# Kernel tuning notes

Measured on AMD Instinct MI355X. Metric: run time of the kernel, lower is better.

The kernel has to match this reference:

```python
"""Hybrid decoder trunk: DEPTH layers of a Hymba-style parallel-head-group block.

Per layer (pre-RMSNorm everywhere, Conformer macaron channel mixing):
  x = x + 0.5 * SwiGLU_1(RMSNorm(x))
  h = RMSNorm(x); z = h @ W_in (one combined projection, columns partitioned)
  y = concat[ gMLP chunked causal spatial gating (4 groups x 128),
              LongNet dilated sliding-window attention (6 heads x 128,
                QK-norm + partial rotary, 3 (window, dilation) branches merged
                by their softmax denominators),
              GLA chunked gated linear attention (6 heads, dk=64, dv=128) ]
  x = x + y @ W_out
  x = x + 0.5 * SwiGLU_2(RMSNorm(x))
Input x: (BATCH, SEQ, D_MODEL) float32. Output: (BATCH, SEQ, D_MODEL).
All token mixers are causal.
"""
import jax, jax.numpy as jnp
from jax import lax
import numpy as np

D_MODEL = 2048
BATCH = 4
SEQ = 8192
DEPTH = 4

HEAD_DIM = 128
D_MIX = D_MODEL
D_FF = 256 * ((8 * D_MODEL // 3 + 255) // 256)
EPS = 1e-6

SG_WIDTH = D_MIX // 4
SG_GROUPS = SG_WIDTH // HEAD_DIM
SG_CHUNK = 128

ATT_WIDTH = 3 * D_MIX // 8
ATT_HEADS = ATT_WIDTH // HEAD_DIM
DILATED_PAIRS = ((128, 1), (512, 4), (2048, 16))
ROPE_THETA = 500000.0
ROPE_DIMS = HEAD_DIM // 4

GLA_WIDTH = D_MIX - SG_WIDTH - ATT_WIDTH
GLA_HEADS = GLA_WIDTH // HEAD_DIM
GLA_DV = HEAD_DIM
GLA_DK = GLA_DV // 2
GLA_CHUNK = 64
GLA_GATE_RANK = 16
GLA_GATE_NORMALIZER = 16.0

SPLIT_SIZES = (SG_WIDTH, SG_WIDTH,
               ATT_WIDTH, ATT_WIDTH, ATT_WIDTH,
               GLA_HEADS * GLA_DK, GLA_HEADS * GLA_DK,
               GLA_WIDTH, GLA_WIDTH,
               GLA_GATE_RANK)
N_IN = sum(SPLIT_SIZES)


def rms_norm(x, g):
    xf = x.astype(jnp.float32)
    y = xf * lax.rsqrt(jnp.mean(xf * xf, axis=-1, keepdims=True) + EPS)
    return (y * g).astype(x.dtype)


def swiglu(h, w_gate, w_up, w_down):
    return (jax.nn.silu(h @ w_gate) * (h @ w_up)) @ w_down


def rope_tables(seq_len):
    pos = jnp.arange(seq_len, dtype=jnp.float32)
    inv_freq = ROPE_THETA ** (-jnp.arange(0, ROPE_DIMS, 2, dtype=jnp.float32) / ROPE_DIMS)
    ang = pos[:, None] * inv_freq[None, :]
    return jnp.cos(ang), jnp.sin(ang)


def apply_partial_rope(t, cos, sin):
    r = ROPE_DIMS // 2
    c = cos[None, :, None, :]
    s = sin[None, :, None, :]
    t1, t2, rest = t[..., :r], t[..., r:2 * r], t[..., 2 * r:]
    return jnp.concatenate([t1 * c - t2 * s, t2 * c + t1 * s, rest], axis=-1)


def spatial_gating(u, v, norm_g, w_s, b_s):
    """gMLP spatial gating unit in causal chunks: u * (W_s v + b).
    u, v: (B, S, SG_WIDTH); w_s: (G, T, T); b_s: (G, T)."""
    B, S, _ = u.shape
    u = jax.nn.gelu(u)
    v = jax.nn.gelu(v)
    v = rms_norm(v.reshape(B, S, SG_GROUPS, HEAD_DIM), norm_g.reshape(SG_GROUPS, HEAD_DIM))
    v = v.reshape(B, S // SG_CHUNK, SG_CHUNK, SG_GROUPS, HEAD_DIM)
    causal = jnp.tril(jnp.ones((SG_CHUNK, SG_CHUNK), dtype=bool))
    w = jnp.where(causal[None], w_s, 0.0)
    sv = jnp.einsum('gts,bnsgc->bntgc', w, v) + b_s.T[:, :, None]
    return u * sv.reshape(B, S, SG_WIDTH)


def dilated_branch(q, k, v, window, dil):
    """Causal dilated sliding window: query t attends to t - j*dil, j = 0..window/dil.
    Keys gathered by stride (residue classes mod dil), then banded blocks.
    q, k, v: (B, S, H, D) float32. Returns normalised output (B, S, H, D) and lse (B, S, H)."""
    B, S, H, D = q.shape
    W = window // dil
    span = dil * W
    L = -(-S // span) * span
    nb = L // span

    def to_blocks(t):
        t = jnp.pad(t, ((0, 0), (0, L - S), (0, 0), (0, 0)))
        t = t.reshape(B, L // dil, dil, H, D).transpose(0, 2, 1, 3, 4)
        return t.reshape(B, dil, nb, W, H, D)

    def with_prev(t):
        prev = jnp.pad(t, ((0, 0), (0, 0), (1, 0), (0, 0), (0, 0), (0, 0)))[:, :, :-1]
        return jnp.concatenate([prev, t], axis=3)

    qb = to_blocks(q)
    kk = with_prev(to_blocks(k))
    vv = with_prev(to_blocks(v))
    s = jnp.einsum('brnqhd,brnkhd->brnhqk', qb, kk, preferred_element_type=jnp.float32)
    qi = jnp.arange(W)[:, None]
    kj = jnp.arange(2 * W)[None, :]
    dist = qi + W - kj
    band = (dist >= 0) & (dist <= W)
    blk = jnp.arange(nb)[:, None, None]
    valid = band[None] & ((blk > 0) | (kj[None] >= W))
    s = jnp.where(valid[None, None, :, None], s, -jnp.inf)
    m = jnp.max(s, axis=-1, keepdims=True)
    p = jnp.exp(s - m)
    l = jnp.sum(p, axis=-1, keepdims=True)
    o = jnp.einsum('brnhqk,brnkhd->brnqhd', p / l, vv)
    lse = (m + jnp.log(l))[..., 0]
    o = o.reshape(B, dil, L // dil, H, D).transpose(0, 2, 1, 3, 4).reshape(B, L, H, D)[:, :S]
    lse = lse.transpose(0, 1, 2, 4, 3).reshape(B, dil, L // dil, H)
    lse = lse.transpose(0, 2, 1, 3).reshape(B, L, H)[:, :S]
    return o, lse


def dilated_attention(q, k, v, q_gain, k_gain, cos, sin):
    """LongNet mixture of dilated attentions with QK-norm and partial rotary."""
    B, S, _ = q.shape
    shp = (B, S, ATT_HEADS, HEAD_DIM)
    q = apply_partial_rope(rms_norm(q.reshape(shp).astype(jnp.float32), q_gain), cos, sin) * HEAD_DIM ** -0.5
    k = apply_partial_rope(rms_norm(k.reshape(shp).astype(jnp.float32), k_gain), cos, sin)
    v = v.reshape(shp).astype(jnp.float32)
    outs, lses = [], []
    for window, dil in DILATED_PAIRS:
        o, lse = dilated_branch(q, k, v, window, dil)
        outs.append(o)
        lses.append(lse)
    wts = jax.nn.softmax(jnp.stack(lses, axis=0), axis=0)
    o = jnp.einsum('gbsh,gbshd->bshd', wts, jnp.stack(outs, axis=0))
    return o.reshape(B, S, ATT_WIDTH)


def gated_linear_attention(q, k, v, g, r, w_gate, b_gate, out_g):
    """GLA: S_t = diag(a_t) S_{t-1} + k_t^T v_t, o_t = q_t S_t, chunked form.
    a_t = sigmoid(r_t W_gate + b)^(1/16) with r_t the rank-16 projection."""
    B, S, _ = q.shape
    H, dk, dv, C = GLA_HEADS, GLA_DK, GLA_DV, GLA_CHUNK
    nc = S // C
    f32 = jnp.float32
    q = q.astype(f32).reshape(B, nc, C, H, dk) * dk ** -0.5
    k = k.astype(f32).reshape(B, nc, C, H, dk)
    v = v.astype(f32).reshape(B, nc, C, H, dv)
    log_a = jax.nn.log_sigmoid((r @ w_gate + b_gate).astype(f32)) / GLA_GATE_NORMALIZER
    b = jnp.cumsum(log_a.reshape(B, nc, C, H, dk), axis=2)
    q_dec = q * jnp.exp(b)
    A = jnp.einsum('bnihk,bnjhk->bnhij', q_dec, k * jnp.exp(-b))
    causal = jnp.tril(jnp.ones((C, C), dtype=bool))
    A = jnp.where(causal, A, 0.0)
    o = jnp.einsum('bnhij,bnjhv->bnihv', A, v)
    b_last = b[:, :, -1]
    U = jnp.einsum('bnjhk,bnjhv->nbhkv', k * jnp.exp(b_last[:, :, None] - b), v)
    decay = jnp.exp(b_last).transpose(1, 0, 2, 3)

    def step(state, inp):
        dec, u = inp
        return dec[..., None] * state + u, state

    _, states = lax.scan(step, jnp.zeros((B, H, dk, dv), f32), (decay, U))
    o = o + jnp.einsum('bnihk,nbhkv->bnihv', q_dec, states)
    o = rms_norm(o.reshape(B, S, H, dv), out_g) * jax.nn.silu(g.astype(f32).reshape(B, S, H, dv))
    return o.reshape(B, S, GLA_WIDTH)


def hybrid_mixer(h, w_in, sg_norm, sg_w, sg_b, q_norm, k_norm,
                 gla_w_gate, gla_b_gate, gla_out_norm, w_out, cos, sin):
    z = h @ w_in
    (a_u, a_v, b_q, b_k, b_v, c_q, c_k, c_v, c_g, c_r) = jnp.split(
        z, np.cumsum(SPLIT_SIZES)[:-1], axis=-1)
    ya = spatial_gating(a_u, a_v, sg_norm, sg_w, sg_b)
    yb = dilated_attention(b_q, b_k, b_v, q_norm, k_norm, cos, sin)
    yc = gated_linear_attention(c_q, c_k, c_v, c_g, c_r, gla_w_gate, gla_b_gate, gla_out_norm)
    y = jnp.concatenate([ya, yb.astype(h.dtype), yc.astype(h.dtype)], axis=-1)
    return y @ w_out


def setup_inputs(seed: int = 0) -> dict:
    key = jax.random.key(seed)
    ks = jax.random.split(key, 17)
    f32 = jnp.float32

    def nrm(k, shape, scale):
        return jax.random.normal(k, shape, f32) * scale

    def gain(k, shape):
        return 1.0 + 0.02 * jax.random.normal(k, shape, f32)

    return {
        "x": nrm(ks[0], (BATCH, SEQ, D_MODEL), 1.0),
        "ffn_norm": gain(ks[1], (DEPTH, 2, D_MODEL)),
        "ffn_w_gate": nrm(ks[2], (DEPTH, 2, D_MODEL, D_FF), D_MODEL ** -0.5),
        "ffn_w_up": nrm(ks[3], (DEPTH, 2, D_MODEL, D_FF), D_MODEL ** -0.5),
        "ffn_w_down": nrm(ks[4], (DEPTH, 2, D_FF, D_MODEL), D_FF ** -0.5),
        "mix_norm": gain(ks[5], (DEPTH, D_MODEL)),
        "w_in": nrm(ks[6], (DEPTH, D_MODEL, N_IN), D_MODEL ** -0.5),
        "sg_norm": gain(ks[7], (DEPTH, SG_WIDTH)),
        "sg_w": nrm(ks[8], (DEPTH, SG_GROUPS, SG_CHUNK, SG_CHUNK), SG_CHUNK ** -0.5),
        "sg_b": gain(ks[9], (DEPTH, SG_GROUPS, SG_CHUNK)),
        "q_norm": gain(ks[10], (DEPTH, HEAD_DIM)),
        "k_norm": gain(ks[11], (DEPTH, HEAD_DIM)),
        "gla_w_gate": nrm(ks[12], (DEPTH, GLA_GATE_RANK, GLA_HEADS * GLA_DK), GLA_GATE_RANK ** -0.5),
        "gla_b_gate": nrm(ks[13], (DEPTH, GLA_HEADS * GLA_DK), 0.1),
        "gla_out_norm": gain(ks[14], (DEPTH, GLA_DV)),
        "w_out": nrm(ks[15], (DEPTH, D_MIX, D_MODEL), D_MIX ** -0.5),
    }


def reference(x, ffn_norm, ffn_w_gate, ffn_w_up, ffn_w_down, mix_norm, w_in,
              sg_norm, sg_w, sg_b, q_norm, k_norm, gla_w_gate, gla_b_gate,
              gla_out_norm, w_out):
    cos, sin = rope_tables(x.shape[1])
    for l in range(DEPTH):
        x = x + 0.5 * swiglu(rms_norm(x, ffn_norm[l, 0]), ffn_w_gate[l, 0], ffn_w_up[l, 0], ffn_w_down[l, 0])
        x = x + hybrid_mixer(rms_norm(x, mix_norm[l]), w_in[l], sg_norm[l], sg_w[l], sg_b[l],
                             q_norm[l], k_norm[l], gla_w_gate[l], gla_b_gate[l],
                             gla_out_norm[l], w_out[l], cos, sin)
        x = x + 0.5 * swiglu(rms_norm(x, ffn_norm[l, 1]), ffn_w_gate[l, 1], ffn_w_up[l, 1], ffn_w_down[l, 1])
    return x
```

## Files before the change

### kernel.hip

```cpp
#include <hip/hip_runtime.h>
#include <cstdio>
#include <cstdint>
#include <cmath>
namespace pg8 {
#define PG8_LAS __attribute__((address_space(3)))
typedef unsigned short bf16_t;
typedef short bf16x8 __attribute__((ext_vector_type(8)));
typedef float f32x4 __attribute__((ext_vector_type(4)));
typedef unsigned u32x4 __attribute__((ext_vector_type(4)));
constexpr int BM = 256, BK = 64, HALF = 128, HTB = HALF * BK * 2  , STAGE_BYTES = 8 * HTB, NXCD = 8, WGM = 8;

__host__ __device__ __forceinline__ int lds_byte(int r, int c) { const int st = (r >> 4) * 2 + (c >> 5), rr = r & 15, cc = c & 31, ob = rr * 64 + cc * 2; return st * 1024 + (ob ^ (((ob >> 9) & 1) << 5)); }
__host__ __device__ __forceinline__ void stage_rc(int b, int& R, int& C) { const int st = b / 1024, sb = b % 1024, swz = sb ^ (((sb >> 9) & 1) << 5); R = (st >> 1) * 16 + swz / 64; C = (st & 1) * 32 + (swz % 64) / 2; }
__host__ __device__ __forceinline__ int perm32(int rho) { const int n = rho >> 4, i = rho & 15; return 8 * (i >> 2) + 4 * n + (i & 3); }

struct Unit { int pm, pn; };
struct Gemm { const bf16_t* A; const bf16_t* Bt; int M, N, K; };

struct StaticOrder {
    int nM, nN, nwg, G, c;
    __host__ __device__ void init(int M, int N, int G_, int c_) { nM = M / BM; nN = N / BM; nwg = nM * nN; G = G_; c = c_; }
    __host__ __device__ bool next(int i, Unit& u) const {
        const long L = (long)i * G + c; if (L >= nwg) return false;
        int wgid = (int)L; { const int q = nwg / NXCD, r = nwg % NXCD, xcd = wgid % NXCD, off = wgid / NXCD; wgid = (xcd < r ? xcd * (q + 1) : r * (q + 1) + (xcd - r) * q) + off; }
// ... 121 lines not shown
#undef PG8_MMA
#undef PG8_WAIT_V
#undef PG8_WAIT_L
#undef PG8_BAR
#undef PG8_SCHED
}
}
namespace pg8 {
struct EpiSwiGLU {
    static constexpr bool PERM = true, AFTER_DRAIN = false;
    bf16_t* O; int ldc;
    __device__ __forceinline__ void operator()(const f32x4 (&acc)[2][2][4][2], const Unit& u, int wr, int wc, int fr, int fq) const {
        const int row0 = u.pm * BM + wr * 64 + fr, col0 = u.pn * HALF + wc * 32 + 8 * fq;
#pragma unroll
        for (int ai = 0; ai < 2; ++ai)
#pragma unroll
            for (int m = 0; m < 4; ++m) { bf16_t* rowp = O + (size_t)(row0 + ai * HALF + m * 16) * ldc + col0;
                float h[8];
#pragma unroll
                for (int n = 0; n < 2; ++n)
#pragma unroll
                    for (int j = 0; j < 4; ++j) { const float g = acc[ai][0][m][n][j], up = acc[ai][1][m][n][j];
                        h[4 * n + j] = g * __builtin_amdgcn_rcpf(1.0f + __expf(-g)) * up; }
                u32x4 w; w.x = cvt_pk_bf16(h[0], h[1]); w.y = cvt_pk_bf16(h[2], h[3]); w.z = cvt_pk_bf16(h[4], h[5]); w.w = cvt_pk_bf16(h[6], h[7]);
                *(u32x4*)rowp = w; }
    }
};
struct EpiResid {
    static constexpr bool PERM = false, AFTER_DRAIN = false;
    const float* base; float* out; int ldc; float scale;
    __device__ __forceinline__ void operator()(const f32x4 (&acc)[2][2][4][2], const Unit& u, int wr, int wc, int fr, int fq) const {
        const int row0 = u.pm * BM + wr * 64 + fr, col0 = u.pn * BM + wc * 32 + 4 * fq;
#pragma unroll
        for (int ai = 0; ai < 2; ++ai)
#pragma unroll
            for (int m = 0; m < 4; ++m) { const size_t off = (size_t)(row0 + ai * HALF + m * 16) * ldc + col0;
                f32x4 bs[2][2];
#pragma unroll
                for (int bj = 0; bj < 2; ++bj)
#pragma unroll
                    for (int n = 0; n < 2; ++n) bs[bj][n] = *(const f32x4*)(base + off + bj * HALF + n * 16);
#pragma unroll
                for (int bj = 0; bj < 2; ++bj)
#pragma unroll
                    for (int n = 0; n < 2; ++n) *(f32x4*)(out + off + bj * HALF + n * 16) = bs[bj][n] + acc[ai][bj][m][n] * scale;
                asm volatile("" ::: "memory"); }
    }
};
struct EpiZ {
    static constexpr bool PERM = true, AFTER_DRAIN = false;
    bf16_t* Z; int ldz; float* R; int nz_tiles;
    __device__ __forceinline__ void operator()(const f32x4 (&acc)[2][2][4][2], const Unit& u, int wr, int wc, int fr, int fq) const {
        const int row0 = u.pm * BM + wr * 64 + fr;
        if (u.pn < nz_tiles) {
            const int col0 = u.pn * BM + wc * 32 + 8 * fq;
#pragma unroll
            for (int ai = 0; ai < 2; ++ai)
#pragma unroll
                for (int m = 0; m < 4; ++m) { bf16_t* rowp = Z + (size_t)(row0 + ai * HALF + m * 16) * ldz + col0;
#pragma unroll
                    for (int bj = 0; bj < 2; ++bj) { const f32x4 v0 = acc[ai][bj][m][0], v1 = acc[ai][bj][m][1];
                        u32x4 w; w.x = cvt_pk_bf16(v0[0], v0[1]); w.y = cvt_pk_bf16(v0[2], v0[3]); w.z = cvt_pk_bf16(v1[0], v1[1]); w.w = cvt_pk_bf16(v1[2], v1[3]);
                        *(u32x4*)(rowp + bj * HALF) = w; } }
        } else if (wc == 0 && fq < 2) {
#pragma unroll
            for (int ai = 0; ai < 2; ++ai)
#pragma unroll
                for (int m = 0; m < 4; ++m) { float* rp = R + (size_t)(row0 + ai * HALF + m * 16) * 16 + 8 * fq;
                    *(f32x4*)rp = acc[ai][0][m][0]; *(f32x4*)(rp + 4) = acc[ai][0][m][1]; }
        }
    }
};
}
constexpr int NWAVES = 8;
constexpr int BATCH = 4, SEQ = 8192, DM = 2048, DFF = 5632, DEPTH = 4;
constexpr int M = BATCH * SEQ;
constexpr int NIN = 5648, NZ = 5632, NINP = 5888;
constexpr int ZLD = NZ;
constexpr int ZC_AU = 0, ZC_AV = 512, ZC_BQ = 1024, ZC_BK = 1792, ZC_BV = 2560, ZC_CQ = 3328, ZC_CK = 3712, ZC_CV = 4096, ZC_CG = 4864;
// ... 246 lines not shown
        for (int e = 0; e < 8; ++e) v[e] = v[e] * rstd * gg[e];
        *(LAS v4u*)(VN + t * LD128 + ch * 16) = pack8(v);
    }
    __syncthreads();
    f32x4 acc[8];
#pragma unroll
    for (int ct = 0; ct < 8; ++ct) acc[ct] = (f32x4){0.f, 0.f, 0.f, 0.f};
    const int nks = (w >> 1) + 1;
#pragma unroll
    for (int ks = 0; ks < 4; ++ks) {
        if (ks < nks) {
            const bf16x8 af = lds_row8(WM + (16 * w + c16) * LD128 + (32 * ks + 8 * g4) * 2);
            const LAS unsigned char* vb = VN + (32 * ks + 8 * g4 + q4) * LD128 + (4 * p4) * 2;
#pragma unroll
            for (int ct = 0; ct < 8; ++ct) {
                const bf16x8 bfr = cat8(lds_tr4(vb + ct * 32), lds_tr4(vb + 4 * LD128 + ct * 32));
                acc[ct] = MFMA16(bfr, af, acc[ct]);
            }
        }
    }
    const int t = 16 * w + c16; const float bias = sgb[g * 128 + t];
    const bf16* up = z + (R0 + t) * ZLD + ZC_AU + 128 * g + 4 * g4;
    bf16* yp = y + (R0 + t) * DM + YC_A + 128 * g + 4 * g4;
#pragma unroll
    for (int ct = 0; ct < 8; ++ct) {
        const v2u uw = *(const v2u*)(up + 16 * ct);
        const float u0 = gelu_tanh(bflo(uw.x)), u1 = gelu_tanh(bfhi(uw.x)), u2 = gelu_tanh(bflo(uw.y)), u3 = gelu_tanh(bfhi(uw.y));
        v2u o; o.x = pk2(u0 * (acc[ct][0] + bias), u1 * (acc[ct][1] + bias)); o.y = pk2(u2 * (acc[ct][2] + bias), u3 * (acc[ct][3] + bias));
        *(v2u*)(yp + 16 * ct) = o;
    }
    __syncthreads();
}

__device__ __forceinline__ void attn_unit(LAS unsigned char* lds, const bf16* __restrict__ z, const float* __restrict__ qgain, const float* __restrict__ kgain,
                                          const float* __restrict__ ropec, const float* __restrict__ ropes, bf16* __restrict__ og, float* __restrict__ lse,
                                          int ua, int tid, int w, int lane) {
    const int gi = ua / 1536; int rem = ua - gi * 1536;
    const int dil = (gi == 0) ? 1 : (gi == 1) ? 4 : 16, nblk = 64 / dil;
    const int b = rem / 384; rem -= b * 384; const int h = rem >> 6; rem &= 63;
    const int r = rem / nblk, nb = rem - r * nblk;
    const size_t rowbase = (size_t)b * SEQ;
    const int c16 = lane & 15, g4 = lane >> 4, q4 = c16 >> 2, p4 = lane & 3;
    LAS unsigned char* KS = lds; LAS unsigned char* VS = lds + 256 * LD128;
#pragma unroll 2
    for (int it = 0; it < 8; ++it) {
        const int c = tid + 512 * it, row = c >> 4, ch = c & 15;
        const int si = 128 * (nb - 1) + row; const bool ok = si >= 0;
        const int t = ok ? si * dil + r : 0;
        const bf16* zr = z + (rowbase + t) * ZLD + 128 * h + 8 * ch;
        v4u kw = *(const v4u*)(zr + ZC_BK), vw = *(const v4u*)(zr + ZC_BV);
        if (!ok) { kw = (v4u){0u, 0u, 0u, 0u}; vw = kw; }
        float kf[8]; unpack8(kw, kf); float ss = 0.f;
#pragma unroll
        for (int e = 0; e < 8; ++e) ss += kf[e] * kf[e];
        ss += __shfl_xor(ss, 1); ss += __shfl_xor(ss, 2); ss += __shfl_xor(ss, 4); ss += __shfl_xor(ss, 8);
        const float rstd = rsqrtf(ss * (1.f / 128.f) + EPS);
        const f32x4 g0 = *(const f32x4*)(kgain + 8 * ch), g1 = *(const f32x4*)(kgain + 8 * ch + 4);
        const float gg[8] = {g0.x, g0.y, g0.z, g0.w, g1.x, g1.y, g1.z, g1.w};
#pragma unroll
        for (int e = 0; e < 8; ++e) kf[e] = kf[e] * rstd * gg[e];
        float pr[8];
#pragma unroll
        for (int e = 0; e < 8; ++e) pr[e] = __shfl_xor(kf[e], 2);
        if (ch < 4) {
            const float* cp = ropec + t * 16 + 8 * (ch & 1); const float* sp = ropes + t * 16 + 8 * (ch & 1);
            const f32x4 c0 = *(const f32x4*)cp, c1 = *(const f32x4*)(cp + 4), s0 = *(const f32x4*)sp, s1 = *(const f32x4*)(sp + 4);
            const float cc[8] = {c0.x, c0.y, c0.z, c0.w, c1.x, c1.y, c1.z, c1.w}, sn[8] = {s0.x, s0.y, s0.z, s0.w, s1.x, s1.y, s1.z, s1.w};
            const float sg = (ch < 2) ? -1.f : 1.f;
#pragma unroll
            for (int e = 0; e < 8; ++e) kf[e] = kf[e] * cc[e] + sg * pr[e] * sn[e];
        }
        *(LAS v4u*)(KS + row * LD128 + ch * 16) = pack8(kf);
        *(LAS v4u*)(VS + row * LD128 + ch * 16) = vw;
    }
    const int qi = 16 * w + c16; const int tq = (128 * nb + qi) * dil + r;
    bf16x8 qf[4];
    {
        const bf16* zq = z + (rowbase + tq) * ZLD + ZC_BQ + 128 * h + 8 * g4;
        float qv[4][8]; float ss = 0.f;
#pragma unroll
        for (int ks = 0; ks < 4; ++ks) { const v4u qw = *(const v4u*)(zq + 32 * ks); unpack8(qw, qv[ks]);
#pragma unroll
            for (int e = 0; e < 8; ++e) ss += qv[ks][e] * qv[ks][e]; }
        ss += __shfl_xor(ss, 16); ss += __shfl_xor(ss, 32);
        const float rstd = rsqrtf(ss * (1.f / 128.f) + EPS);
#pragma unroll
        for (int ks = 0; ks < 4; ++ks) { const float* gp = qgain + 32 * ks + 8 * g4; const f32x4 g0 = *(const f32x4*)gp, g1 = *(const f32x4*)(gp + 4);
            const float gg[8] = {g0.x, g0.y, g0.z, g0.w, g1.x, g1.y, g1.z, g1.w};
#pragma unroll
            for (int e = 0; e < 8; ++e) qv[ks][e] = qv[ks][e] * rstd * gg[e]; }
        {
            const float* cp = ropec + tq * 16 + 8 * (g4 & 1); const float* sp = ropes + tq * 16 + 8 * (g4 & 1);
            const f32x4 c0 = *(const f32x4*)cp, c1 = *(const f32x4*)(cp + 4), s0 = *(const f32x4*)sp, s1 = *(const f32x4*)(sp + 4);
            const float cc[8] = {c0.x, c0.y, c0.z, c0.w, c1.x, c1.y, c1.z, c1.w}, sn[8] = {s0.x, s0.y, s0.z, s0.w, s1.x, s1.y, s1.z, s1.w};
            const float sg = (g4 < 2) ? -1.f : 1.f;
#pragma unroll
            for (int e = 0; e < 8; ++e) { const float pr = __shfl_xor(qv[0][e], 32); qv[0][e] = qv[0][e] * cc[e] + sg * pr * sn[e]; }
        }
#pragma unroll
        for (int ks = 0; ks < 4; ++ks) {
#pragma unroll
            for (int e = 0; e < 8; ++e) qv[ks][e] *= 0.08838834764831845f;
            qf[ks] = __builtin_bit_cast(bf16x8, pack8(qv[ks])); }
    }
    __syncthreads();
    f32x4 sc[9];
#pragma unroll
    for (int j = 0; j < 9; ++j) {
        sc[j] = (f32x4){0.f, 0.f, 0.f, 0.f};
        const LAS unsigned char* kp = KS + (16 * (w + j) + c16) * LD128 + 16 * g4;
#pragma unroll
        for (int ks = 0; ks < 4; ++ks) sc[j] = MFMA16(lds_row8(kp + 64 * ks), qf[ks], sc[j]);
    }
    float mx = -1e30f;
#pragma unroll
    for (int j = 0; j < 9; ++j)
#pragma unroll
        for (int e = 0; e < 4; ++e) { const int kj = 16 * (w + j) + 4 * g4 + e; const int dist = qi + 128 - kj;
            const bool valid = (dist >= 0) && (dist <= 128) && (nb > 0 || kj >= 128);
            sc[j][e] = valid ? sc[j][e] : -1e30f; mx = fmaxf(mx, sc[j][e]); }
    mx = fmaxf(mx, __shfl_xor(mx, 16)); mx = fmaxf(mx, __shfl_xor(mx, 32));
    float l = 0.f;
#pragma unroll
    for (int j = 0; j < 9; ++j)
#pragma unroll
        for (int e = 0; e < 4; ++e) { const float p = __expf(sc[j][e] - mx); sc[j][e] = p; l += p; }
    l += __shfl_xor(l, 16); l += __shfl_xor(l, 32);
    f32x4 oa[8];
#pragma unroll
    for (int ct = 0; ct < 8; ++ct) oa[ct] = (f32x4){0.f, 0.f, 0.f, 0.f};
#pragma unroll
    for (int s = 0; s < 5; ++s) {
        v4u pw; pw.x = pk2(sc[2 * s][0], sc[2 * s][1]); pw.y = pk2(sc[2 * s][2], sc[2 * s][3]);
        if (s < 4) { pw.z = pk2(sc[2 * s + 1][0], sc[2 * s + 1][1]); pw.w = pk2(sc[2 * s + 1][2], sc[2 * s + 1][3]); } else { pw.z = 0u; pw.w = 0u; }
        const bf16x8 pf = __builtin_bit_cast(bf16x8, pw);
        const int kt0 = w + 2 * s, kt1 = (w + 2 * s + 1 > 15) ? 15 : (w + 2 * s + 1);
        const LAS unsigned char* v0 = VS + (16 * kt0 + 4 * g4 + q4) * LD128 + 8 * p4;
        const LAS unsigned char* v1 = VS + (16 * kt1 + 4 * g4 + q4) * LD128 + 8 * p4;
#pragma unroll
        for (int ct = 0; ct < 8; ++ct) oa[ct] = MFMA16(cat8(lds_tr4(v0 + 32 * ct), lds_tr4(v1 + 32 * ct)), pf, oa[ct]);
    }
    const float inv = 1.0f / l;
    const size_t orow = (size_t)gi * M + rowbase + tq;
    bf16* op = og + orow * 768 + 128 * h + 4 * g4;
#pragma unroll
    for (int ct = 0; ct < 8; ++ct) { v2u o; o.x = pk2(oa[ct][0] * inv, oa[ct][1] * inv); o.y = pk2(oa[ct][2] * inv, oa[ct][3] * inv); *(v2u*)(op + 16 * ct) = o; }
    if (g4 == 0) lse[orow * 6 + h] = mx + __logf(l);
    __syncthreads();
}

__device__ __forceinline__ void gla_gates(LAS unsigned char* lds, const float* __restrict__ rb, const float* __restrict__ wg, const float* __restrict__ bg, int h, int w, int lane,
                                          float (&bl)[8], float& blast) {
    float wcol[16];
#pragma unroll
    for (int i = 0; i < 16; ++i) wcol[i] = wg[i * 384 + 64 * h + lane];
    const float bias = bg[64 * h + lane];
    const float r0 = rb[(8 * w) * 16 + lane], r1 = rb[(8 * w + 4) * 16 + lane];
    float run = 0.f;
#pragma unroll
    for (int it = 0; it < 8; ++it) {
        float x = bias;
#pragma unroll
        for (int i = 0; i < 16; ++i) x += __int_as_float(__builtin_amdgcn_readlane(__float_as_int(it < 4 ? r0 : r1), (it & 3) * 16 + i)) * wcol[i];
        const float la = (fminf(x, 0.f) - __logf(1.0f + __expf(-fabsf(x)))) * (1.f / 16.f);
        run += la; bl[it] = run;
    }
    LAS float* T = (LAS float*)lds;
    T[w * 64 + lane] = run;
    __syncthreads();
    float off = 0.f, tot = 0.f;
#pragma unroll
    for (int ww = 0; ww < 8; ++ww) { const float tv = T[ww * 64 + lane]; tot += tv; off += (ww < w) ? tv : 0.f; }
#pragma unroll
    for (int it = 0; it < 8; ++it) bl[it] += off;
    blast = tot;
}
__device__ __forceinline__ void gla_g1_unit(LAS unsigned char* lds, const bf16* __restrict__ z, const float* __restrict__ rbuf, const float* __restrict__ wg, const float* __restrict__ bg,
                                            float* __restrict__ UT, float* __restrict__ dec, int u1, int tid, int w, int lane) {
    const int h = u1 % 6, chunk = u1 / 6; const size_t R0 = (size_t)chunk * 64;
    const int c16 = lane & 15, g4 = lane >> 4, q4 = c16 >> 2, p4 = lane & 3;
    LAS unsigned char* KT = lds + 2048; LAS unsigned char* VS = KT + 64 * LD64;
// ... 108 lines not shown
    const bf16* gp = z + (R0 + i) * ZLD + ZC_CG + 128 * h + 64 * vh + 4 * g4;
    bf16* yp = y + (R0 + i) * DM + YC_C + 128 * h + 64 * vh + 4 * g4;
    const float* ogp = outg + 64 * vh + 4 * g4;
#pragma unroll
    for (int c4 = 0; c4 < 4; ++c4) {
        const v2u gw = *(const v2u*)(gp + 16 * c4); const f32x4 og4 = *(const f32x4*)(ogp + 16 * c4);
        v2u o; o.x = pk2(acc[c4][0] * rstd * og4.x * silu_f(bflo(gw.x)), acc[c4][1] * rstd * og4.y * silu_f(bfhi(gw.x)));
        o.y = pk2(acc[c4][2] * rstd * og4.z * silu_f(bflo(gw.y)), acc[c4][3] * rstd * og4.w * silu_f(bfhi(gw.y)));
        *(v2u*)(yp + 16 * c4) = o;
    }
    __syncthreads();
}
__device__ __forceinline__ void attn_merge(const bf16* __restrict__ og, const float* __restrict__ lse, bf16* __restrict__ y, int gtid, int ngt) {
    for (int idx = gtid; idx < M * 96; idx += ngt) {
        const int row = idx / 96, cc = idx - row * 96, h = cc >> 4;
        const float l0 = lse[(size_t)row * 6 + h], l1 = lse[((size_t)M + row) * 6 + h], l2 = lse[((size_t)2 * M + row) * 6 + h];
        const float mx = fmaxf(l0, fmaxf(l1, l2));
        float w0 = __expf(l0 - mx), w1 = __expf(l1 - mx), w2 = __expf(l2 - mx);
        const float inv = 1.0f / (w0 + w1 + w2); w0 *= inv; w1 *= inv; w2 *= inv;
        float a[8], b[8], c[8];
        unpack8(*(const v4u*)(og + (size_t)row * 768 + 8 * cc), a);
        unpack8(*(const v4u*)(og + ((size_t)M + row) * 768 + 8 * cc), b);
        unpack8(*(const v4u*)(og + ((size_t)2 * M + row) * 768 + 8 * cc), c);
#pragma unroll
        for (int e = 0; e < 8; ++e) a[e] = w0 * a[e] + w1 * b[e] + w2 * c[e];
        *(v4u*)(y + (size_t)row * DM + YC_B + 8 * cc) = pack8(a);
    }
}

#ifndef DBG_MASK
#define DBG_MASK 0xFFFF
#endif
#define PH(b) if constexpr ((DBG_MASK >> (b)) & 1)
typedef const __attribute__((address_space(4))) Args* ArgP;
#define PHASE_BEGIN() ArgP ap = (ArgP)__builtin_amdgcn_kernarg_segment_ptr(); asm volatile("" : "+s"(ap)); \
    unsigned char* const ws = ap->ws; int tid = threadIdx.x; asm volatile("" : "+v"(tid)); \
    const int lane = tid & 63, wave = __builtin_amdgcn_readfirstlane(tid >> 6), G = gridDim.x, bx = blockIdx.x; \
    const int gw = bx * NWAVES + wave, ngw = G * NWAVES, gtid = bx * (NWAVES * 64) + tid, ngt = G * NWAVES * 64; \
    (void)ws; (void)lane; (void)wave; (void)gw; (void)ngw; (void)gtid; (void)ngt; \
    LAS unsigned char* lds = (LAS unsigned char*)lds_raw

__global__ void __launch_bounds__(NWAVES * 64, 2) hymba_fwd(Args args) {
    extern __shared__ __attribute__((aligned(16))) unsigned char lds_raw[];
    {
        LAS unsigned char* lds0 = (LAS unsigned char*)lds_raw;
        for (int u = threadIdx.x; u < (LDS_BYTES - LDSCTL_OFF) / 4; u += NWAVES * 64) ((LAS unsigned*)(lds0 + LDSCTL_OFF))[u] = 0u;
    }
    __syncthreads();
    XcdBarrier bar = xcd_barrier_post((unsigned*)(args.ws + WS_CTL) + CW_BAR, (volatile LAS unsigned*)((LAS unsigned char*)lds_raw + LDSCTL_OFF) + 8);
#define GRID_BAR() xcd_barrier(bar)

    PH(0) { PHASE_BEGIN(); prologue(ap, ws, lds, gw, ngw, wave, lane, gtid, ngt); }
    GRID_BAR();

    for (int s = 0; s < 3 * DEPTH; ++s) {
        const int l = s / 3, k = s - 3 * l, f = k >> 1;
        PH(1) { PHASE_BEGIN();
            const float* xin = (s == 0) ? ap->in[0] : ap->out;
            const float* gain = (k == 1) ? ap->in[5] + (size_t)l * DM : ap->in[1] + (size_t)(l * 2 + f) * DM;
            norm_phase(xin, gain, (bf16*)(ws + WS_H), gw, ngw, lane); }
        GRID_BAR();
        if (k != 1) {
            PH(2) { PHASE_BEGIN();
                const bf16* Bt = (const bf16*)(ws + WS_W + (size_t)l * W_LAYER + (f ? WL_GU1 : WL_GU0));
                pg8::Gemm g{(const bf16*)(ws + WS_H), Bt, M, 2 * DFF, DM}; pg8::StaticOrder S; S.init(M, 2 * DFF, G, bx);
                pg8::EpiSwiGLU E{(bf16*)(ws + WS_HZ), DFF};
                pg8::gemm_phase<pg8::EpiSwiGLU, pg8::StaticOrder, true, true>(lds, g, S, E); }
        } else {
            PH(4) { PHASE_BEGIN();
                const bf16* Bt = (const bf16*)(ws + WS_W + (size_t)l * W_LAYER + WL_IN);
                pg8::Gemm g{(const bf16*)(ws + WS_H), Bt, M, NINP, DM}; pg8::StaticOrder S; S.init(M, NINP, G, bx);
                pg8::EpiZ E{(bf16*)(ws + WS_HZ), ZLD, (float*)(ws + WS_R), NZ / 256};
                pg8::gemm_phase<pg8::EpiZ, pg8::StaticOrder, true, true>(lds, g, S, E); }
            GRID_BAR();
            for (int u = blockIdx.x; u < 4608 + 3072 + 1024; u += gridDim.x) {
                if (u < 4608) { PH(5) { PHASE_BEGIN();
                    const float* ropec = (const float*)(ws + WS_ROPE);
                    attn_unit(lds, (const bf16*)(ws + WS_HZ), ap->in[10] + (size_t)l * 128, ap->in[11] + (size_t)l * 128, ropec, ropec + SEQ * 16, (bf16*)(ws + WS_OG), (float*)(ws + WS_LSE), u, tid, wave, lane); } }
                else if (u < 4608 + 3072) { PH(6) { PHASE_BEGIN();
                    gla_g1_unit(lds, (const bf16*)(ws + WS_HZ), (const float*)(ws + WS_R), ap->in[12] + (size_t)l * 16 * 384, ap->in[13] + (size_t)l * 384, (float*)(ws + WS_H), (float*)(ws + WS_DEC), u - 4608, tid, wave, lane); } }
                else { PH(7) { PHASE_BEGIN();
                    gmlp_unit(lds, (const bf16*)(ws + WS_HZ), ap->in[8] + (size_t)l * 4 * 128 * 128, ap->in[9] + (size_t)l * 512, ap->in[7] + (size_t)l * 512, (bf16*)(ws + WS_Y), u - (4608 + 3072), tid, wave, lane); } }
            }
            GRID_BAR();
            PH(8) { PHASE_BEGIN(); gla_scan((float*)(ws + WS_H), (const float*)(ws + WS_DEC), gtid, ngt); }
            GRID_BAR();
            for (int u = blockIdx.x; u < 3072; u += gridDim.x) { PH(9) { PHASE_BEGIN();
                gla_g3_unit(lds, (const bf16*)(ws + WS_HZ), (const float*)(ws + WS_R), ap->in[12] + (size_t)l * 16 * 384, ap->in[13] + (size_t)l * 384, ap->in[14] + (size_t)l * 128,
                            (const float*)(ws + WS_H), (bf16*)(ws + WS_Y), u, tid, wave, lane); } }
            PH(10) { PHASE_BEGIN(); attn_merge((const bf16*)(ws + WS_OG), (const float*)(ws + WS_LSE), (bf16*)(ws + WS_Y), gtid, ngt); }
        }
        GRID_BAR();
        PH(3) { PHASE_BEGIN();
            const float* xin = (s == 0) ? ap->in[0] : ap->out;
            const unsigned char* wl = ws + WS_W + (size_t)l * W_LAYER;
            const bf16* A = (k == 1) ? (const bf16*)(ws + WS_Y) : (const bf16*)(ws + WS_HZ);
            const bf16* Bt = (const bf16*)(wl + ((k == 1) ? WL_OUT : (f ? WL_D1 : WL_D0)));
            pg8::Gemm g{A, Bt, M, DM, (k == 1) ? DM : DFF}; pg8::StaticOrder S; S.init(M, DM, G, bx);
            pg8::EpiResid E{xin, ap->out, DM, (k == 1) ? 1.0f : 0.5f};
            pg8::gemm_phase<pg8::EpiResid, pg8::StaticOrder, true, true>(lds, g, S, E); }
        GRID_BAR();
    }
}

extern "C" void kernel_launch(void* const* d_in, const int* in_sizes, int n_in, void* d_out, int out_size, void* d_ws, size_t ws_size, hipStream_t stream) {
    static int grid = 0;
    if (grid == 0) {
        if (n_in != 16 || in_sizes[0] != M * DM || out_size != M * DM || ws_size < WS_END) { fprintf(stderr, "kernel_launch: shape/workspace mismatch (n_in %d, ws %zu, need %zu)\n", n_in, ws_size, (size_t)WS_END); grid = -1; return; }
        int dev = 0, cus = 0, per_cu = 0;
        if (hipGetDevice(&dev) != hipSuccess || hipDeviceGetAttribute(&cus, hipDeviceAttributeMultiprocessorCount, dev) != hipSuccess) { grid = -1; return; }
        if (hipFuncSetAttribute((const void*)hymba_fwd, hipFuncAttributeMaxDynamicSharedMemorySize, LDS_BYTES) != hipSuccess) { fprintf(stderr, "kernel_launch: hipFuncSetAttribute failed\n"); grid = -1; return; }
        if (hipOccupancyMaxActiveBlocksPerMultiprocessor(&per_cu, (const void*)hymba_fwd, NWAVES * 64, LDS_BYTES) != hipSuccess || per_cu < 1) fprintf(stderr, "kernel_launch: occupancy query says %d\n", per_cu);
        (void)hipGetLastError();
        grid = cus;
    }
    if (grid < 0) return;
    if (hipMemsetAsync((char*)d_ws + WS_CTL, 0, CTL_ZERO_BYTES, stream) != hipSuccess) return;
    Args a{};
    for (int i = 0; i < 16; ++i) a.in[i] = (const float*)d_in[i];
    a.out = (float*)d_out; a.ws = (unsigned char*)d_ws;
    for (int i = 0; i < 16; ++i) a.inv_freq[i] = (float)std::pow(500000.0, -(double)i / 16.0);
    hipLaunchKernelGGL(hymba_fwd, dim3(grid), dim3(NWAVES * 64), LDS_BYTES, stream, a);
}
```

Before: 21.71 ms.

## Precompute QK-norm/RoPE in a prepass and software-pipeline attention after GLA scan

Q and K normalization, rotary embedding and the softmax scale are moved into a grid-wide prepass that rewrites the projected Q/K in place, so attention units only copy K/V into LDS. The attention phase becomes a persistent loop that prefetches the next unit's K/V/Q into registers while computing the current one. It is rescheduled to run after the GLA scan with an XCD-aware unit order, which takes it out of the phase shared with the GLA and gMLP units. The residual epilogue now issues all base loads before its stores, and probe-only repeat macros are added; the in-place Q/K rewrite and the larger register footprint add risk.

New measurement: 21.49 ms. No clear change (-1.0%).

```diff
diff --git a/kernel.hip b/kernel.hip
--- a/kernel.hip
+++ b/kernel.hip
@@ -177,19 +177,22 @@
     __device__ __forceinline__ void operator()(const f32x4 (&acc)[2][2][4][2], const Unit& u, int wr, int wc, int fr, int fq) const {
         const int row0 = u.pm * BM + wr * 64 + fr, col0 = u.pn * BM + wc * 32 + 4 * fq;
 #pragma unroll
-        for (int ai = 0; ai < 2; ++ai)
+        for (int ai = 0; ai < 2; ++ai) {
+            f32x4 bs[4][2][2];
 #pragma unroll
             for (int m = 0; m < 4; ++m) { const size_t off = (size_t)(row0 + ai * HALF + m * 16) * ldc + col0;
-                f32x4 bs[2][2];
 #pragma unroll
                 for (int bj = 0; bj < 2; ++bj)
 #pragma unroll
-                    for (int n = 0; n < 2; ++n) bs[bj][n] = *(const f32x4*)(base + off + bj * HALF + n * 16);
+                    for (int n = 0; n < 2; ++n) bs[m][bj][n] = *(const f32x4*)(base + off + bj * HALF + n * 16); }
+#pragma unroll
+            for (int m = 0; m < 4; ++m) { const size_t off = (size_t)(row0 + ai * HALF + m * 16) * ldc + col0;
 #pragma unroll
                 for (int bj = 0; bj < 2; ++bj)
 #pragma unroll
-                    for (int n = 0; n < 2; ++n) *(f32x4*)(out + off + bj * HALF + n * 16) = bs[bj][n] + acc[ai][bj][m][n] * scale;
-                asm volatile("" ::: "memory"); }
+                    for (int n = 0; n < 2; ++n) *(f32x4*)(out + off + bj * HALF + n * 16) = bs[m][bj][n] + acc[ai][bj][m][n] * scale; }
+            asm volatile("" ::: "memory");
+        }
     }
 };
 struct EpiZ {
@@ -502,78 +505,86 @@
     __syncthreads();
 }
 
-__device__ __forceinline__ void attn_unit(LAS unsigned char* lds, const bf16* __restrict__ z, const float* __restrict__ qgain, const float* __restrict__ kgain,
-                                          const float* __restrict__ ropec, const float* __restrict__ ropes, bf16* __restrict__ og, float* __restrict__ lse,
-                                          int ua, int tid, int w, int lane) {
-    const int gi = ua / 1536; int rem = ua - gi * 1536;
-    const int dil = (gi == 0) ? 1 : (gi == 1) ? 4 : 16, nblk = 64 / dil;
-    const int b = rem / 384; rem -= b * 384; const int h = rem >> 6; rem &= 63;
-    const int r = rem / nblk, nb = rem - r * nblk;
-    const size_t rowbase = (size_t)b * SEQ;
-    const int c16 = lane & 15, g4 = lane >> 4, q4 = c16 >> 2, p4 = lane & 3;
-    LAS unsigned char* KS = lds; LAS unsigned char* VS = lds + 256 * LD128;
-#pragma unroll 2
+__device__ __forceinline__ void qk_prepass(bf16* __restrict__ z, const float* __restrict__ qgain, const float* __restrict__ kgain, const float* __restrict__ ropec, const float* __restrict__ ropes,
+                                           int gw, int ngw, int lane) {
+    const int ch = lane & 15;
+    const f32x4 q0 = *(const f32x4*)(qgain + 8 * ch), q1 = *(const f32x4*)(qgain + 8 * ch + 4), k0 = *(const f32x4*)(kgain + 8 * ch), k1 = *(const f32x4*)(kgain + 8 * ch + 4);
+    const float qg[8] = {q0.x, q0.y, q0.z, q0.w, q1.x, q1.y, q1.z, q1.w}, kg[8] = {k0.x, k0.y, k0.z, k0.w, k1.x, k1.y, k1.z, k1.w};
+    const float sg = (ch < 2) ? -1.f : 1.f;
+    for (int m = gw; m < M; m += ngw) {
+        bf16* zr = z + (size_t)m * ZLD + ZC_BQ + 8 * lane;
+        const int t = m & (SEQ - 1);
+        v4u w[3];
+#pragma unroll
+        for (int it = 0; it < 3; ++it) w[it] = *(const v4u*)(zr + 512 * it);
+        float cc[8], sn[8];
+        {
+            const float* cp = ropec + t * 16 + 8 * (ch & 1); const float* sp = ropes + t * 16 + 8 * (ch & 1);
+            const f32x4 c0 = *(const f32x4*)cp, c1 = *(const f32x4*)(cp + 4), s0 = *(const f32x4*)sp, s1 = *(const f32x4*)(sp + 4);
+            cc[0] = c0.x; cc[1] = c0.y; cc[2] = c0.z; cc[3] = c0.w; cc[4] = c1.x; cc[5] = c1.y; cc[6] = c1.z; cc[7] = c1.w;
+            sn[0] = s0.x; sn[1] = s0.y; sn[2] = s0.z; sn[3] = s0.w; sn[4] = s1.x; sn[5] = s1.y; sn[6] = s1.z; sn[7] = s1.w;
+        }
+#pragma unroll
+        for (int it = 0; it < 3; ++it) {
+            const bool isq = (4 * it + (lane >> 4)) < 6;
+            float f[8]; unpack8(w[it], f); float ss = 0.f;
+#pragma unroll
+            for (int e = 0; e < 8; ++e) ss += f[e] * f[e];
+            ss += __shfl_xor(ss, 1); ss += __shfl_xor(ss, 2); ss += __shfl_xor(ss, 4); ss += __shfl_xor(ss, 8);
+            const float rstd = rsqrtf(ss * (1.f / 128.f) + EPS);
+#pragma unroll
+            for (int e = 0; e < 8; ++e) f[e] = f[e] * rstd * (isq ? qg[e] : kg[e]);
+            float pr[8];
+#pragma unroll
+            for (int e = 0; e < 8; ++e) pr[e] = __shfl_xor(f[e], 2);
+            if (ch < 4) {
+#pragma unroll
+                for (int e = 0; e < 8; ++e) f[e] = f[e] * cc[e] + sg * pr[e] * sn[e];
+            }
+            const float sc = isq ? 0.08838834764831845f : 1.0f;
+#pragma unroll
+            for (int e = 0; e < 8; ++e) f[e] *= sc;
+            *(v4u*)(zr + 512 * it) = pack8(f);
+        }
+    }
+}
+struct AttnDesc { int gi, dil, h, r, nb; size_t rowbase; };
+__device__ __forceinline__ AttnDesc attn_decode(int ua) {
+    AttnDesc d; d.gi = ua / 1536; int rem = ua - d.gi * 1536;
+    d.dil = (d.gi == 0) ? 1 : (d.gi == 1) ? 4 : 16; const int nblk = 64 / d.dil;
+    const int b = rem / 384; rem -= b * 384; d.h = rem >> 6; rem &= 63;
+    d.r = rem / nblk; d.nb = rem - d.r * nblk; d.rowbase = (size_t)b * SEQ; return d;
+}
+struct AttnRegs { v4u k[8], v[8], q[4]; };
+__device__ __forceinline__ void attn_issue(const bf16* __restrict__ z, const AttnDesc& d, AttnRegs& R, int tid, int w, int lane) {
+#pragma unroll
     for (int it = 0; it < 8; ++it) {
         const int c = tid + 512 * it, row = c >> 4, ch = c & 15;
-        const int si = 128 * (nb - 1) + row; const bool ok = si >= 0;
-        const int t = ok ? si * dil + r : 0;
-        const bf16* zr = z + (rowbase + t) * ZLD + 128 * h + 8 * ch;
+        const int si = 128 * (d.nb - 1) + row; const bool ok = si >= 0;
+        const int t = ok ? si * d.dil + d.r : 0;
+        const bf16* zr = z + (d.rowbase + t) * ZLD + 128 * d.h + 8 * ch;
         v4u kw = *(const v4u*)(zr + ZC_BK), vw = *(const v4u*)(zr + ZC_BV);
         if (!ok) { kw = (v4u){0u, 0u, 0u, 0u}; vw = kw; }
-        float kf[8]; unpack8(kw, kf); float ss = 0.f;
-#pragma unroll
-        for (int e = 0; e < 8; ++e) ss += kf[e] * kf[e];
-        ss += __shfl_xor(ss, 1); ss += __shfl_xor(ss, 2); ss += __shfl_xor(ss, 4); ss += __shfl_xor(ss, 8);
-        const float rstd = rsqrtf(ss * (1.f / 128.f) + EPS);
-        const f32x4 g0 = *(const f32x4*)(kgain + 8 * ch), g1 = *(const f32x4*)(kgain + 8 * ch + 4);
-        const float gg[8] = {g0.x, g0.y, g0.z, g0.w, g1.x, g1.y, g1.z, g1.w};
-#pragma unroll
-        for (int e = 0; e < 8; ++e) kf[e] = kf[e] * rstd * gg[e];
-        float pr[8];
-#pragma unroll
-        for (int e = 0; e < 8; ++e) pr[e] = __shfl_xor(kf[e], 2);
-        if (ch < 4) {
-            const float* cp = ropec + t * 16 + 8 * (ch & 1); const float* sp = ropes + t * 16 + 8 * (ch & 1);
-            const f32x4 c0 = *(const f32x4*)cp, c1 = *(const f32x4*)(cp + 4), s0 = *(const f32x4*)sp, s1 = *(const f32x4*)(sp + 4);
-            const float cc[8] = {c0.x, c0.y, c0.z, c0.w, c1.x, c1.y, c1.z, c1.w}, sn[8] = {s0.x, s0.y, s0.z, s0.w, s1.x, s1.y, s1.z, s1.w};
-            const float sg = (ch < 2) ? -1.f : 1.f;
-#pragma unroll
-            for (int e = 0; e < 8; ++e) kf[e] = kf[e] * cc[e] + sg * pr[e] * sn[e];
-        }
-        *(LAS v4u*)(KS + row * LD128 + ch * 16) = pack8(kf);
-        *(LAS v4u*)(VS + row * LD128 + ch * 16) = vw;
-    }
-    const int qi = 16 * w + c16; const int tq = (128 * nb + qi) * dil + r;
-    bf16x8 qf[4];
-    {
-        const bf16* zq = z + (rowbase + tq) * ZLD + ZC_BQ + 128 * h + 8 * g4;
-        float qv[4][8]; float ss = 0.f;
-#pragma unroll
-        for (int ks = 0; ks < 4; ++ks) { const v4u qw = *(const v4u*)(zq + 32 * ks); unpack8(qw, qv[ks]);
-#pragma unroll
-            for (int e = 0; e < 8; ++e) ss += qv[ks][e] * qv[ks][e]; }
-        ss += __shfl_xor(ss, 16); ss += __shfl_xor(ss, 32);
-        const float rstd = rsqrtf(ss * (1.f / 128.f) + EPS);
-#pragma unroll
-        for (int ks = 0; ks < 4; ++ks) { const float* gp = qgain + 32 * ks + 8 * g4; const f32x4 g0 = *(const f32x4*)gp, g1 = *(const f32x4*)(gp + 4);
-            const float gg[8] = {g0.x, g0.y, g0.z, g0.w, g1.x, g1.y, g1.z, g1.w};
-#pragma unroll
-            for (int e = 0; e < 8; ++e) qv[ks][e] = qv[ks][e] * rstd * gg[e]; }
-        {
-            const float* cp = ropec + tq * 16 + 8 * (g4 & 1); const float* sp = ropes + tq * 16 + 8 * (g4 & 1);
-            const f32x4 c0 = *(const f32x4*)cp, c1 = *(const f32x4*)(cp + 4), s0 = *(const f32x4*)sp, s1 = *(const f32x4*)(sp + 4);
-            const float cc[8] = {c0.x, c0.y, c0.z, c0.w, c1.x, c1.y, c1.z, c1.w}, sn[8] = {s0.x, s0.y, s0.z, s0.w, s1.x, s1.y, s1.z, s1.w};
-            const float sg = (g4 < 2) ? -1.f : 1.f;
-#pragma unroll
-            for (int e = 0; e < 8; ++e) { const float pr = __shfl_xor(qv[0][e], 32); qv[0][e] = qv[0][e] * cc[e] + sg * pr * sn[e]; }
-        }
-#pragma unroll
-        for (int ks = 0; ks < 4; ++ks) {
-#pragma unroll
-            for (int e = 0; e < 8; ++e) qv[ks][e] *= 0.08838834764831845f;
-            qf[ks] = __builtin_bit_cast(bf16x8, pack8(qv[ks])); }
-    }
-    __syncthreads();
+        R.k[it] = kw; R.v[it] = vw;
+    }
+    const int tq = (128 * d.nb + 16 * w + (lane & 15)) * d.dil + d.r;
+    const bf16* zq = z + (d.rowbase + tq) * ZLD + ZC_BQ + 128 * d.h + 8 * (lane >> 4);
+#pragma unroll
+    for (int ks = 0; ks < 4; ++ks) R.q[ks] = *(const v4u*)(zq + 32 * ks);
+}
+__device__ __forceinline__ void attn_stage(LAS unsigned char* lds, const AttnRegs& R, int tid) {
+    LAS unsigned char* KS = lds; LAS unsigned char* VS = lds + 256 * LD128;
+#pragma unroll
+    for (int it = 0; it < 8; ++it) {
+        const int c = tid + 512 * it, row = c >> 4, ch = c & 15;
+        *(LAS v4u*)(KS + row * LD128 + ch * 16) = R.k[it];
+        *(LAS v4u*)(VS + row * LD128 + ch * 16) = R.v[it];
+    }
+}
+__device__ __forceinline__ void attn_compute(LAS unsigned char* lds, const AttnDesc& d, const bf16x8 (&qf)[4], bf16* __restrict__ og, float* __restrict__ lse, int w, int lane) {
+    const int c16 = lane & 15, g4 = lane >> 4, q4 = c16 >> 2, p4 = lane & 3;
+    const LAS unsigned char* KS = lds; const LAS unsigned char* VS = lds + 256 * LD128;
+    const int qi = 16 * w + c16; const int tq = (128 * d.nb + qi) * d.dil + d.r;
     f32x4 sc[9];
 #pragma unroll
     for (int j = 0; j < 9; ++j) {
@@ -587,7 +598,7 @@
     for (int j = 0; j < 9; ++j)
 #pragma unroll
         for (int e = 0; e < 4; ++e) { const int kj = 16 * (w + j) + 4 * g4 + e; const int dist = qi + 128 - kj;
-            const bool valid = (dist >= 0) && (dist <= 128) && (nb > 0 || kj >= 128);
+            const bool valid = (dist >= 0) && (dist <= 128) && (d.nb > 0 || kj >= 128);
             sc[j][e] = valid ? sc[j][e] : -1e30f; mx = fmaxf(mx, sc[j][e]); }
     mx = fmaxf(mx, __shfl_xor(mx, 16)); mx = fmaxf(mx, __shfl_xor(mx, 32));
     float l = 0.f;
@@ -611,12 +622,28 @@
         for (int ct = 0; ct < 8; ++ct) oa[ct] = MFMA16(cat8(lds_tr4(v0 + 32 * ct), lds_tr4(v1 + 32 * ct)), pf, oa[ct]);
     }
     const float inv = 1.0f / l;
-    const size_t orow = (size_t)gi * M + rowbase + tq;
-    bf16* op = og + orow * 768 + 128 * h + 4 * g4;
+    const size_t orow = (size_t)d.gi * M + d.rowbase + tq;
+    bf16* op = og + orow * 768 + 128 * d.h + 4 * g4;
 #pragma unroll
     for (int ct = 0; ct < 8; ++ct) { v2u o; o.x = pk2(oa[ct][0] * inv, oa[ct][1] * inv); o.y = pk2(oa[ct][2] * inv, oa[ct][3] * inv); *(v2u*)(op + 16 * ct) = o; }
-    if (g4 == 0) lse[orow * 6 + h] = mx + __logf(l);
-    __syncthreads();
+    if (g4 == 0) lse[orow * 6 + d.h] = mx + __logf(l);
+}
+__device__ __forceinline__ void attn_phase(LAS unsigned char* lds, const bf16* __restrict__ z, bf16* __restrict__ og, float* __restrict__ lse, int vc, int G, int tid, int w, int lane) {
+    AttnRegs R; AttnDesc d = attn_decode(vc < 4608 ? vc : 0);
+    attn_issue(z, d, R, tid, w, lane);
+    for (int ua = vc; ua < 4608; ua += G) {
+        asm volatile("" : "+s"(w), "+v"(tid));
+        lane = tid & 63;
+        attn_stage(lds, R, tid);
+        bf16x8 qf[4];
+#pragma unroll
+        for (int ks = 0; ks < 4; ++ks) qf[ks] = __builtin_bit_cast(bf16x8, R.q[ks]);
+        const AttnDesc dc = d;
+        __syncthreads();
+        if (ua + G < 4608) { d = attn_decode(ua + G); attn_issue(z, d, R, tid, w, lane); }
+        attn_compute(lds, dc, qf, og, lse, w, lane);
+        __syncthreads();
+    }
 }
 
 __device__ __forceinline__ void gla_gates(LAS unsigned char* lds, const float* __restrict__ rb, const float* __restrict__ wg, const float* __restrict__ bg, int h, int w, int lane,
@@ -791,6 +818,14 @@
 #define DBG_MASK 0xFFFF
 #endif
 #define PH(b) if constexpr ((DBG_MASK >> (b)) & 1)
+#ifndef PROBE_MASK
+#define PROBE_MASK 0
+#endif
+#if PROBE_MASK
+#define REP(b) int nrep_##b = 1 + ((PROBE_MASK >> (b)) & 1); asm volatile("" : "+s"(nrep_##b)); _Pragma("unroll 1") for (int rep_ = 0; rep_ < nrep_##b; ++rep_)
+#else
+#define REP(b) for (int rep_ = 0; rep_ < 1; ++rep_)
+#endif
 typedef const __attribute__((address_space(4))) Args* ArgP;
 #define PHASE_BEGIN() ArgP ap = (ArgP)__builtin_amdgcn_kernarg_segment_ptr(); asm volatile("" : "+s"(ap)); \
     unsigned char* const ws = ap->ws; int tid = threadIdx.x; asm volatile("" : "+v"(tid)); \
@@ -809,54 +844,57 @@
     XcdBarrier bar = xcd_barrier_post((unsigned*)(args.ws + WS_CTL) + CW_BAR, (volatile LAS unsigned*)((LAS unsigned char*)lds_raw + LDSCTL_OFF) + 8);
 #define GRID_BAR() xcd_barrier(bar)
 
-    PH(0) { PHASE_BEGIN(); prologue(ap, ws, lds, gw, ngw, wave, lane, gtid, ngt); }
+    REP(0) PH(0) { PHASE_BEGIN(); prologue(ap, ws, lds, gw, ngw, wave, lane, gtid, ngt); }
     GRID_BAR();
 
     for (int s = 0; s < 3 * DEPTH; ++s) {
         const int l = s / 3, k = s - 3 * l, f = k >> 1;
-        PH(1) { PHASE_BEGIN();
+        REP(1) PH(1) { PHASE_BEGIN();
             const float* xin = (s == 0) ? ap->in[0] : ap->out;
             const float* gain = (k == 1) ? ap->in[5] + (size_t)l * DM : ap->in[1] + (size_t)(l * 2 + f) * DM;
             norm_phase(xin, gain, (bf16*)(ws + WS_H), gw, ngw, lane); }
         GRID_BAR();
         if (k != 1) {
-            PH(2) { PHASE_BEGIN();
+            REP(2) PH(2) { PHASE_BEGIN();
                 const bf16* Bt = (const bf16*)(ws + WS_W + (size_t)l * W_LAYER + (f ? WL_GU1 : WL_GU0));
                 pg8::Gemm g{(const bf16*)(ws + WS_H), Bt, M, 2 * DFF, DM}; pg8::StaticOrder S; S.init(M, 2 * DFF, G, bx);
                 pg8::EpiSwiGLU E{(bf16*)(ws + WS_HZ), DFF};
                 pg8::gemm_phase<pg8::EpiSwiGLU, pg8::StaticOrder, true, true>(lds, g, S, E); }
         } else {
-            PH(4) { PHASE_BEGIN();
+            REP(4) PH(4) { PHASE_BEGIN();
                 const bf16* Bt = (const bf16*)(ws + WS_W + (size_t)l * W_LAYER + WL_IN);
                 pg8::Gemm g{(const bf16*)(ws + WS_H), Bt, M, NINP, DM}; pg8::StaticOrder S; S.init(M, NINP, G, bx);
                 pg8::EpiZ E{(bf16*)(ws + WS_HZ), ZLD, (float*)(ws + WS_R), NZ / 256};
                 pg8::gemm_phase<pg8::EpiZ, pg8::StaticOrder, true, true>(lds, g, S, E); }
             GRID_BAR();
-            for (int u = blockIdx.x; u < 4608 + 3072 + 1024; u += gridDim.x) {
-                if (u < 4608) { PH(5) { PHASE_BEGIN();
-                    const float* ropec = (const float*)(ws + WS_ROPE);
-                    attn_unit(lds, (const bf16*)(ws + WS_HZ), ap->in[10] + (size_t)l * 128, ap->in[11] + (size_t)l * 128, ropec, ropec + SEQ * 16, (bf16*)(ws + WS_OG), (float*)(ws + WS_LSE), u, tid, wave, lane); } }
-                else if (u < 4608 + 3072) { PH(6) { PHASE_BEGIN();
-                    gla_g1_unit(lds, (const bf16*)(ws + WS_HZ), (const float*)(ws + WS_R), ap->in[12] + (size_t)l * 16 * 384, ap->in[13] + (size_t)l * 384, (float*)(ws + WS_H), (float*)(ws + WS_DEC), u - 4608, tid, wave, lane); } }
+            REP(5) { PH(5) { PHASE_BEGIN();
+                const float* ropec = (const float*)(ws + WS_ROPE);
+                qk_prepass((bf16*)(ws + WS_HZ), ap->in[10] + (size_t)l * 128, ap->in[11] + (size_t)l * 128, ropec, ropec + SEQ * 16, gw, ngw, lane); }
+              for (int u = blockIdx.x; u < 3072 + 1024; u += gridDim.x) {
+                if (u < 3072) { PH(6) { PHASE_BEGIN();
+                    gla_g1_unit(lds, (const bf16*)(ws + WS_HZ), (const float*)(ws + WS_R), ap->in[12] + (size_t)l * 16 * 384, ap->in[13] + (size_t)l * 384, (float*)(ws + WS_H), (float*)(ws + WS_DEC), u, tid, wave, lane); } }
                 else { PH(7) { PHASE_BEGIN();
-                    gmlp_unit(lds, (const bf16*)(ws + WS_HZ), ap->in[8] + (size_t)l * 4 * 128 * 128, ap->in[9] + (size_t)l * 512, ap->in[7] + (size_t)l * 512, (bf16*)(ws + WS_Y), u - (4608 + 3072), tid, wave, lane); } }
-            }
+                    gmlp_unit(lds, (const bf16*)(ws + WS_HZ), ap->in[8] + (size_t)l * 4 * 128 * 128, ap->in[9] + (size_t)l * 512, ap->in[7] + (size_t)l * 512, (bf16*)(ws + WS_Y), u - 3072, tid, wave, lane); } }
+              } }
             GRID_BAR();
             PH(8) { PHASE_BEGIN(); gla_scan((float*)(ws + WS_H), (const float*)(ws + WS_DEC), gtid, ngt); }
+            REP(12) { PH(12) { PHASE_BEGIN();
+                const int vc = (G % 8 == 0) ? (bx % 8) * (G / 8) + bx / 8 : bx;
+                attn_phase(lds, (const bf16*)(ws + WS_HZ), (bf16*)(ws + WS_OG), (float*)(ws + WS_LSE), vc, G, tid, wave, lane); } }
             GRID_BAR();
-            for (int u = blockIdx.x; u < 3072; u += gridDim.x) { PH(9) { PHASE_BEGIN();
+            REP(9) for (int u = blockIdx.x; u < 3072; u += gridDim.x) { PH(9) { PHASE_BEGIN();
                 gla_g3_unit(lds, (const bf16*)(ws + WS_HZ), (const float*)(ws + WS_R), ap->in[12] + (size_t)l * 16 * 384, ap->in[13] + (size_t)l * 384, ap->in[14] + (size_t)l * 128,
                             (const float*)(ws + WS_H), (bf16*)(ws + WS_Y), u, tid, wave, lane); } }
-            PH(10) { PHASE_BEGIN(); attn_merge((const bf16*)(ws + WS_OG), (const float*)(ws + WS_LSE), (bf16*)(ws + WS_Y), gtid, ngt); }
+            REP(10) PH(10) { PHASE_BEGIN(); attn_merge((const bf16*)(ws + WS_OG), (const float*)(ws + WS_LSE), (bf16*)(ws + WS_Y), gtid, ngt); }
         }
         GRID_BAR();
-        PH(3) { PHASE_BEGIN();
-            const float* xin = (s == 0) ? ap->in[0] : ap->out;
+        REP(3) PH(3) { PHASE_BEGIN();
+            const float* xin = (s == 0 && rep_ == 0) ? ap->in[0] : ap->out;
             const unsigned char* wl = ws + WS_W + (size_t)l * W_LAYER;
             const bf16* A = (k == 1) ? (const bf16*)(ws + WS_Y) : (const bf16*)(ws + WS_HZ);
             const bf16* Bt = (const bf16*)(wl + ((k == 1) ? WL_OUT : (f ? WL_D1 : WL_D0)));
             pg8::Gemm g{A, Bt, M, DM, (k == 1) ? DM : DFF}; pg8::StaticOrder S; S.init(M, DM, G, bx);
-            pg8::EpiResid E{xin, ap->out, DM, (k == 1) ? 1.0f : 0.5f};
+            pg8::EpiResid E{xin, ap->out, DM, (rep_ != 0) ? 0.0f : (k == 1) ? 1.0f : 0.5f};
             pg8::gemm_phase<pg8::EpiResid, pg8::StaticOrder, true, true>(lds, g, S, E); }
         GRID_BAR();
     }
```
